# Kernel optimization log

Measured on AMD Instinct MI355X. Metric: run time of the kernel, lower is better.

Reference implementation:

```python
"""One inference step (DEPTH layers) of a hybrid parallel-branch decoder trunk.

Each layer (sandwich-normalised, NoPE):
  h = RMSNorm(x)
  [q | k | v | B | C | u | gate_logits] = h @ w_in          (one combined input projection)
  attention branch: sliding-window (128) GQA with learned per-head sinks -> @ w_attn_o (to D_MODEL)
  conv branch:      B * conv3(C * u) (causal depthwise width-3)      -> @ w_conv_o (to D_MODEL)
  merged = sigmoid(g_attn) * attn_branch + sigmoid(g_conv) * conv_branch
  x = x + RMSNorm(merged @ w_out)
  x = x + RMSNorm(W_down relu(W_up RMSNorm(x))^2)

Inputs:
  x_prompt   (BATCH, SEQ, D_MODEL)          positions 0..SEQ-1
  x_sample   (DEC_BATCH, DEC_SEQ, D_MODEL)  positions PAST_LEN..PAST_LEN+DEC_SEQ-1
  cache_k    (DEPTH, DEC_BATCH, CACHE_LEN, N_KV_HEADS, HEAD_DIM)  keys of the last CACHE_LEN positions
  cache_v    (DEPTH, DEC_BATCH, CACHE_LEN, N_KV_HEADS, HEAD_DIM)
  state_conv (DEPTH, DEC_BATCH, CONV_WIDTH-1, CONV_DIM)           last 2 conv-input rows
  weights stacked along a leading DEPTH axis.
Returns the tuple:
  (y_prompt (BATCH, SEQ, D_MODEL),
   y_sample (DEC_BATCH, DEC_SEQ, D_MODEL),
   new_k_prompt (DEPTH, BATCH, CACHE_LEN, N_KV_HEADS, HEAD_DIM),
   new_v_prompt (DEPTH, BATCH, CACHE_LEN, N_KV_HEADS, HEAD_DIM),
   new_conv_prompt (DEPTH, BATCH, CONV_WIDTH-1, CONV_DIM),
   new_k_sample (DEPTH, DEC_BATCH, CACHE_LEN, N_KV_HEADS, HEAD_DIM),
   new_v_sample (DEPTH, DEC_BATCH, CACHE_LEN, N_KV_HEADS, HEAD_DIM),
   new_conv_sample (DEPTH, DEC_BATCH, CONV_WIDTH-1, CONV_DIM))
"""
import jax, jax.numpy as jnp
from jax import lax

D_MODEL = 1024
BATCH = 8
SEQ = 2048
DEPTH = 2
DEC_BATCH = 128
DEC_SEQ = 8
PAST_LEN = 8192

HEAD_DIM = 64
N_HEADS = 8
N_KV_HEADS = 2
GROUP = N_HEADS // N_KV_HEADS
ATTN_DIM = N_HEADS * HEAD_DIM
KV_DIM = N_KV_HEADS * HEAD_DIM
WINDOW = 128
BLOCK = WINDOW
CONV_DIM = D_MODEL // 2
CONV_WIDTH = 3
D_FF = 4 * D_MODEL
N_BRANCH = 2
IN_DIM = ATTN_DIM + 2 * KV_DIM + 3 * CONV_DIM + N_BRANCH * D_MODEL
CACHE_LEN = min(WINDOW, PAST_LEN)
EPS = 1e-6


def rms_norm(x, g):
    xf = x.astype(jnp.float32)
    y = xf * lax.rsqrt(jnp.mean(xf * xf, axis=-1, keepdims=True) + EPS)
    return (y * g.astype(jnp.float32)).astype(x.dtype)


def split_projection(z):
    outs = []
    off = 0
    for width in (ATTN_DIM, KV_DIM, KV_DIM, CONV_DIM, CONV_DIM, CONV_DIM, N_BRANCH * D_MODEL):
        outs.append(z[..., off:off + width])
        off += width
    return outs


def attend(q, k, v, mask, sinks):
    s = jnp.einsum('...qkgd,...skd->...kgqs', q, k).astype(jnp.float32) * (HEAD_DIM ** -0.5)
    s = jnp.where(mask, s, -jnp.inf)
    sink = jnp.broadcast_to(sinks.astype(jnp.float32)[:, :, None, None], s.shape[:-1] + (1,))
    p = jax.nn.softmax(jnp.concatenate([s, sink], axis=-1), axis=-1)[..., :-1]
    return jnp.einsum('...kgqs,...skd->...qkgd', p.astype(v.dtype), v)


def window_attention_prompt(q, k, v, sinks):
    n, s = q.shape[:2]
    nb = s // BLOCK
    qb = q.reshape(n, nb, BLOCK, N_KV_HEADS, GROUP, HEAD_DIM)

    def with_prev(t):
        tb = t.reshape(n, nb, BLOCK, N_KV_HEADS, HEAD_DIM)
        prev = jnp.pad(tb[:, :-1], ((0, 0), (1, 0), (0, 0), (0, 0), (0, 0)))
        return jnp.concatenate([prev, tb], axis=2)

    kk, vv = with_prev(k), with_prev(v)
    rel = jnp.arange(BLOCK)[:, None] + BLOCK - jnp.arange(2 * BLOCK)[None, :]
    band = (rel >= 0) & (rel < WINDOW)
    kpos = (jnp.arange(nb)[:, None] - 1) * BLOCK + jnp.arange(2 * BLOCK)[None, :]
    mask = (band[None] & (kpos >= 0)[:, None, :])[:, None, None]
    o = attend(qb, kk, vv, mask, sinks)
    return o.reshape(n, s, ATTN_DIM)


def window_attention_sample(q, k_new, v_new, k_buf, v_buf, sinks):
    n, t = q.shape[:2]
    l = k_buf.shape[1]
    kk = jnp.concatenate([k_buf, k_new], axis=1)
    vv = jnp.concatenate([v_buf, v_new], axis=1)
    rel = (l + jnp.arange(t))[:, None] - jnp.arange(l + t)[None, :]
    mask = (rel >= 0) & (rel < WINDOW)
    o = attend(q, kk, vv, mask, sinks)
    return o.reshape(n, t, ATTN_DIM), kk[:, t:], vv[:, t:]


def causal_short_conv(u, u_prev, w):
    t = u.shape[1]
    up = jnp.concatenate([u_prev, u], axis=1)
    z = w[0] * up[:, 0:t]
    for i in range(1, CONV_WIDTH):
        z = z + w[i] * up[:, i:i + t]
    return z, up[:, up.shape[1] - (CONV_WIDTH - 1):]


def decoder_layer(x, buf_k, buf_v, buf_conv, g_mix_pre, g_mix_post, g_mlp_pre, g_mlp_post,
                  w_in, attn_sinks, conv_w, w_attn_o, w_conv_o, w_out, w_up, w_down):
    n, t, _ = x.shape
    h = rms_norm(x, g_mix_pre)
    q, k, v, b_gate, c_gate, u_in, gate_logits = split_projection(h @ w_in)
    q = q.reshape(n, t, N_KV_HEADS, GROUP, HEAD_DIM)
    k = k.reshape(n, t, N_KV_HEADS, HEAD_DIM)
    v = v.reshape(n, t, N_KV_HEADS, HEAD_DIM)
    sinks = attn_sinks.reshape(N_KV_HEADS, GROUP)
    u = c_gate * u_in
    if buf_k is None:
        attn = window_attention_prompt(q, k, v, sinks)
        new_k = k[:, t - CACHE_LEN:]
        new_v = v[:, t - CACHE_LEN:]
        conv_prev = jnp.zeros((n, CONV_WIDTH - 1, CONV_DIM), u.dtype)
    else:
        attn, new_k, new_v = window_attention_sample(q, k, v, buf_k, buf_v, sinks)
        conv_prev = buf_conv
    z, new_conv = causal_short_conv(u, conv_prev, conv_w)
    attn_branch = attn @ w_attn_o
    conv_branch = (b_gate * z) @ w_conv_o
    gates = jax.nn.sigmoid(gate_logits).reshape(n, t, N_BRANCH, D_MODEL)
    mixed = (gates[..., 0, :] * attn_branch + gates[..., 1, :] * conv_branch) @ w_out
    x = x + rms_norm(mixed, g_mix_post)
    hm = rms_norm(x, g_mlp_pre)
    ff = jnp.square(jax.nn.relu(hm @ w_up)) @ w_down
    x = x + rms_norm(ff, g_mlp_post)
    return x, new_k, new_v, new_conv


def setup_inputs(seed: int = 0) -> dict:
    key = jax.random.key(seed)
    ks = jax.random.split(key, 20)
    f32 = jnp.float32

    def nrm(k, shape, scale):
        return jax.random.normal(k, shape, f32) * scale

    def gain(k):
        return 1.0 + 0.01 * jax.random.normal(k, (DEPTH, D_MODEL), f32)

    return {
        'x_prompt': nrm(ks[0], (BATCH, SEQ, D_MODEL), 1.0),
        'x_sample': nrm(ks[1], (DEC_BATCH, DEC_SEQ, D_MODEL), 1.0),
        'cache_k': nrm(ks[2], (DEPTH, DEC_BATCH, CACHE_LEN, N_KV_HEADS, HEAD_DIM), 1.0),
        'cache_v': nrm(ks[3], (DEPTH, DEC_BATCH, CACHE_LEN, N_KV_HEADS, HEAD_DIM), 1.0),
        'state_conv': nrm(ks[4], (DEPTH, DEC_BATCH, CONV_WIDTH - 1, CONV_DIM), 1.0),
        'g_mix_pre': gain(ks[5]),
        'g_mix_post': gain(ks[6]),
        'g_mlp_pre': gain(ks[7]),
        'g_mlp_post': gain(ks[8]),
        'w_in': nrm(ks[9], (DEPTH, D_MODEL, IN_DIM), D_MODEL ** -0.5),
        'attn_sinks': nrm(ks[10], (DEPTH, N_HEADS), 0.5),
        'conv_w': nrm(ks[11], (DEPTH, CONV_WIDTH, CONV_DIM), CONV_WIDTH ** -0.5),
        'w_attn_o': nrm(ks[12], (DEPTH, ATTN_DIM, D_MODEL), ATTN_DIM ** -0.5),
        'w_conv_o': nrm(ks[13], (DEPTH, CONV_DIM, D_MODEL), CONV_DIM ** -0.5),
        'w_out': nrm(ks[14], (DEPTH, D_MODEL, D_MODEL), D_MODEL ** -0.5),
        'w_up': nrm(ks[15], (DEPTH, D_MODEL, D_FF), D_MODEL ** -0.5),
        'w_down': nrm(ks[16], (DEPTH, D_FF, D_MODEL), D_FF ** -0.5),
    }


def reference(x_prompt, x_sample, cache_k, cache_v, state_conv, g_mix_pre, g_mix_post,
              g_mlp_pre, g_mlp_post, w_in, attn_sinks, conv_w, w_attn_o, w_conv_o, w_out,
              w_up, w_down):
    yp, ys = x_prompt, x_sample
    kp, vp, cp, kd, vd, cd = [], [], [], [], [], []
    for l in range(DEPTH):
        params = (g_mix_pre[l], g_mix_post[l], g_mlp_pre[l], g_mlp_post[l], w_in[l],
                  attn_sinks[l], conv_w[l], w_attn_o[l], w_conv_o[l], w_out[l], w_up[l], w_down[l])
        yp, nk, nv, nc = decoder_layer(yp, None, None, None, *params)
        kp.append(nk); vp.append(nv); cp.append(nc)
        ys, nk, nv, nc = decoder_layer(ys, cache_k[l], cache_v[l], state_conv[l], *params)
        kd.append(nk); vd.append(nv); cd.append(nc)
    new_k_prompt = jnp.stack(kp)
    new_v_prompt = jnp.stack(vp)
    new_conv_prompt = jnp.stack(cp)
    new_k_sample = jnp.stack(kd)
    new_v_sample = jnp.stack(vd)
    new_conv_sample = jnp.stack(cd)
    return (yp, ys, new_k_prompt, new_v_prompt, new_conv_prompt, new_k_sample, new_v_sample, new_conv_sample)
```

## Files before the change

kernel.hip:

```cpp
#include <hip/hip_runtime.h>
#include <hip/hip_cooperative_groups.h>
#include <cstdio>
#include <cstdint>
namespace cg = cooperative_groups;
namespace pg8 {
#define PG8_LAS __attribute__((address_space(3)))
typedef unsigned short bf16_t;
typedef short bf16x8 __attribute__((ext_vector_type(8)));
typedef float f32x4 __attribute__((ext_vector_type(4)));
typedef unsigned u32x4 __attribute__((ext_vector_type(4)));
constexpr int BM = 256, BK = 64, HALF = 128, HTB = HALF * BK * 2  , STAGE_BYTES = 8 * HTB, NXCD = 8, WGM = 8;

__host__ __device__ __forceinline__ int lds_byte(int r, int c) { const int st = (r >> 4) * 2 + (c >> 5), rr = r & 15, cc = c & 31, ob = rr * 64 + cc * 2; return st * 1024 + (ob ^ (((ob >> 9) & 1) << 5)); }
__host__ __device__ __forceinline__ void stage_rc(int b, int& R, int& C) { const int st = b / 1024, sb = b % 1024, swz = sb ^ (((sb >> 9) & 1) << 5); R = (st >> 1) * 16 + swz / 64; C = (st & 1) * 32 + (swz % 64) / 2; }
__host__ __device__ __forceinline__ int perm32(int rho) { const int n = rho >> 4, i = rho & 15; return 8 * (i >> 2) + 4 * n + (i & 3); }

struct Unit { int pm, pn, pa, pb, w; };
struct Gemm { const bf16_t* A; const bf16_t* Bt; int M, N, K; };

struct StaticOrder {
    int nM, nN, nwg, G, c;
    __host__ __device__ void init(int M, int N, int G_, int c_) { nM = M / BM; nN = N / BM; nwg = nM * nN; G = G_; c = c_; }
    __host__ __device__ bool next(int i, Unit& u) const {
        const long L = (long)i * G + c; if (L >= nwg) return false;
        int wgid = (int)L; { const int q = nwg / NXCD, r = nwg % NXCD, xcd = wgid % NXCD, off = wgid / NXCD; wgid = (xcd < r ? xcd * (q + 1) : r * (q + 1) + (xcd - r) * q) + off; }
        const int nig = WGM * nN, gid = wgid / nig, fm = gid * WGM, gsz = (nM - fm) < WGM ? (nM - fm) : WGM;
        u.pm = fm + ((wgid % nig) % gsz); u.pn = (wgid % nig) / gsz; u.pa = u.pm; u.pb = u.pn; u.w = 0; return true;
    }
    __device__ __forceinline__ void a_ready(const Unit&) const {}
    __device__ __forceinline__ void done(const Unit&) const {}
};
__device__ __forceinline__ unsigned cvt_pk_bf16(float lo, float hi) { unsigned r; asm volatile("v_cvt_pk_bf16_f32 %0, %1, %2" : "=v"(r) : "v"(lo), "v"(hi)); return r; }
template <class Epi, class Sched, bool ALIGN_EPI = false, bool SP2 = false>
__device__ __forceinline__ void gemm_phase(PG8_LAS unsigned char* lds, const Gemm g, const Sched& S, const Epi& E) {
    int tid_ = threadIdx.x; asm volatile("" : "+v"(tid_));
    const int tid = tid_, wid = __builtin_amdgcn_readfirstlane(tid >> 6), lane = tid & 63, wr = wid >> 2, wc = wid & 3, fr = lane & 15, fq = lane >> 4;
    const int K = g.K, nt = K / BK;
    unsigned voffA[2], voffB[2];
#pragma unroll
    for (int i = 0; i < 2; ++i) { int R, C; stage_rc(tid * 16 + i * 8192, R, C); const int Rb = Epi::PERM ? ((R & ~31) + perm32(R & 31)) : R;
        voffA[i] = (unsigned)(R * K + C) * 2u; voffB[i] = (unsigned)(Rb * K + C) * 2u; }
    const size_t kstep = (size_t)(BK * 2);
    const size_t hstep = (size_t)HALF * K * 2;
    const size_t tstep = 2 * hstep;
    const unsigned ldsw = (unsigned)wid * 1024u;
    const int aoff = lds_byte(wr * 64 + fr, fq * 8), boff = lds_byte(wc * 32 + fr, fq * 8);
#define PG8_SA(b, h) (((b) * 2 + (h)) * HTB)
#define PG8_SB(b, h) ((4 + (b) * 2 + (h)) * HTB)
#define PG8_STAGE(bufoff, gbase, voff) do { _Pragma("unroll") for (int _i = 0; _i < 2; ++_i) \
        __builtin_amdgcn_global_load_lds((const unsigned*)((const char*)(gbase) + (voff)[_i]), (PG8_LAS unsigned*)(lds + (bufoff) + ldsw + _i * 8192), 16, 0, 0); } while (0)
#define PG8_LDA(dst, b, h) do { _Pragma("unroll") for (int m = 0; m < 4; ++m) _Pragma("unroll") for (int k = 0; k < 2; ++k) dst[m][k] = *(const PG8_LAS bf16x8*)(lds + PG8_SA(b, h) + aoff + m * 2048 + k * 1024); } while (0)
#define PG8_LDB(dst, b, h) do { _Pragma("unroll") for (int n = 0; n < 2; ++n) _Pragma("unroll") for (int k = 0; k < 2; ++k) dst[n][k] = *(const PG8_LAS bf16x8*)(lds + PG8_SB(b, h) + boff + n * 2048 + k * 1024); } while (0)
#define PG8_MMA(ai, bj, At, Bt) do { __builtin_amdgcn_s_setprio(1); _Pragma("unroll") for (int m = 0; m < 4; ++m) _Pragma("unroll") for (int n = 0; n < 2; ++n) _Pragma("unroll") for (int k = 0; k < 2; ++k) \
        acc[ai][bj][m][n] = __builtin_amdgcn_mfma_f32_16x16x32_bf16(Bt[n][k], At[m][k], acc[ai][bj][m][n], 0, 0, 0); __builtin_amdgcn_s_setprio(0); } while (0)
#define PG8_WAIT_V(n) asm volatile("s_waitcnt vmcnt(" #n ")" ::: "memory")
#define PG8_WAIT_L(n) asm volatile("s_waitcnt lgkmcnt(" #n ")" ::: "memory")
#define PG8_BAR __builtin_amdgcn_s_barrier()
#define PG8_SCHED __builtin_amdgcn_sched_barrier(0)
    Unit cur, nxt; int ui = 0;
    if (!S.next(0, cur)) return;
    f32x4 acc[2][2][4][2];
#pragma unroll
    for (int a = 0; a < 2; ++a)
#pragma unroll
        for (int b = 0; b < 2; ++b)
#pragma unroll
            for (int m = 0; m < 4; ++m)
#pragma unroll
                for (int n = 0; n < 2; ++n) acc[a][b][m][n] = (f32x4){0.f, 0.f, 0.f, 0.f};
    bf16x8 At[4][2], B0[2][2], B1[2][2];
    const char* cA = (const char*)g.A + (size_t)cur.pa * tstep; const char* cB = (const char*)g.Bt + (size_t)cur.pb * tstep;
    S.a_ready(cur);
    if constexpr (SP2) {
        PG8_STAGE(PG8_SB(0, 0), cB, voffB); PG8_STAGE(PG8_SB(0, 1), cB + hstep, voffB); PG8_STAGE(PG8_SA(0, 0), cA, voffA); PG8_STAGE(PG8_SA(0, 1), cA + hstep, voffA);
        if (wr == 1) PG8_BAR;
        PG8_WAIT_V(2); PG8_BAR;
        PG8_STAGE(PG8_SB(1, 0), cB + kstep, voffB); PG8_STAGE(PG8_SA(1, 0), cA + kstep, voffA); PG8_STAGE(PG8_SB(1, 1), cB + hstep + kstep, voffB);
        PG8_WAIT_V(6); PG8_BAR;
    } else {
        PG8_STAGE(PG8_SB(0, 0), cB, voffB); PG8_STAGE(PG8_SA(0, 0), cA, voffA); PG8_STAGE(PG8_SB(0, 1), cB + hstep, voffB); PG8_STAGE(PG8_SA(0, 1), cA + hstep, voffA);
        if (wr == 1) PG8_BAR;
        PG8_WAIT_V(4); PG8_BAR;
        PG8_STAGE(PG8_SB(1, 0), cB + kstep, voffB); PG8_STAGE(PG8_SA(1, 0), cA + kstep, voffA); PG8_STAGE(PG8_SB(1, 1), cB + hstep + kstep, voffB);
        PG8_WAIT_V(6); PG8_BAR;
    }
    for (;;) {
        const bool has_next = S.next(ui + 1, nxt);
        const char* nA = has_next ? (const char*)g.A + (size_t)nxt.pa * tstep : cA; const char* nB = has_next ? (const char*)g.Bt + (size_t)nxt.pb * tstep : cB;
        for (int t = 0; t < nt; t += 2) {
            const bool last = (t == nt - 2);
            const char* a1 = cA + (size_t)(t + 1) * kstep;
            const char* a2 = last ? nA : cA + (size_t)(t + 2) * kstep; const char* b2 = last ? nB : cB + (size_t)(t + 2) * kstep;
            const char* a3 = a2 + kstep; const char* b3 = b2 + kstep;
            if (last && has_next) S.a_ready(nxt);
            if constexpr (SP2) {
            PG8_LDB(B0, 0, 0); PG8_LDB(B1, 0, 1); PG8_SCHED; PG8_LDA(At, 0, 0); PG8_STAGE(PG8_SA(1, 1), a1 + hstep, voffA);
            PG8_WAIT_V(8); PG8_WAIT_L(0); PG8_BAR; PG8_MMA(0, 0, At, B0); PG8_MMA(0, 1, At, B1); PG8_BAR; PG8_SCHED;
            PG8_LDA(At, 0, 1); PG8_STAGE(PG8_SB(0, 0), b2, voffB); PG8_STAGE(PG8_SB(0, 1), b2 + hstep, voffB); PG8_STAGE(PG8_SA(0, 0), a2, voffA);
            PG8_WAIT_V(8); PG8_WAIT_L(0); PG8_BAR; PG8_MMA(1, 0, At, B0); PG8_MMA(1, 1, At, B1); PG8_BAR; PG8_SCHED;
            PG8_LDB(B0, 1, 0); PG8_LDB(B1, 1, 1); PG8_SCHED; PG8_LDA(At, 1, 0); PG8_STAGE(PG8_SA(0, 1), a2 + hstep, voffA);
            PG8_WAIT_V(8); PG8_WAIT_L(0); PG8_BAR; PG8_MMA(0, 0, At, B0); PG8_MMA(0, 1, At, B1); PG8_BAR; PG8_SCHED;
            PG8_LDA(At, 1, 1); PG8_STAGE(PG8_SB(1, 0), b3, voffB); PG8_STAGE(PG8_SB(1, 1), b3 + hstep, voffB); PG8_STAGE(PG8_SA(1, 0), a3, voffA);
            PG8_WAIT_V(8); PG8_WAIT_L(0); PG8_BAR; PG8_MMA(1, 0, At, B0); PG8_MMA(1, 1, At, B1); PG8_BAR; PG8_SCHED;
            } else {
            PG8_LDB(B0, 0, 0); PG8_SCHED; PG8_LDA(At, 0, 0); PG8_STAGE(PG8_SA(1, 1), a1 + hstep, voffA);
            PG8_WAIT_L(8); PG8_BAR; PG8_WAIT_L(0); PG8_MMA(0, 0, At, B0); PG8_BAR; PG8_SCHED;
            PG8_LDB(B1, 0, 1); PG8_STAGE(PG8_SB(0, 0), b2, voffB);
            PG8_BAR; PG8_WAIT_L(0); PG8_MMA(0, 1, At, B1); PG8_BAR;
            PG8_LDA(At, 0, 1); PG8_STAGE(PG8_SA(0, 0), a2, voffA);
            PG8_BAR; PG8_WAIT_L(0); PG8_MMA(1, 0, At, B0); PG8_BAR; PG8_SCHED;
            PG8_STAGE(PG8_SB(0, 1), b2 + hstep, voffB);
            PG8_WAIT_V(6); PG8_BAR; PG8_MMA(1, 1, At, B1); PG8_BAR;
            PG8_LDB(B0, 1, 0); PG8_SCHED; PG8_LDA(At, 1, 0); PG8_STAGE(PG8_SA(0, 1), a2 + hstep, voffA);
// ... 17 lines not shown
                for (int m = 0; m < 4; ++m)
#pragma unroll
                    for (int n = 0; n < 2; ++n) acc[a][b][m][n] = (f32x4){0.f, 0.f, 0.f, 0.f};
        cur = nxt; cA = nA; cB = nB; ++ui;
        if constexpr (ALIGN_EPI) { if (wr == 1) PG8_BAR; }
    }
    PG8_WAIT_V(0);
    if constexpr (!ALIGN_EPI) { if (wr == 0) PG8_BAR; }
    PG8_BAR;
    if constexpr (Epi::AFTER_DRAIN) { E.fused(acc, cur, wr, wc, fr, fq, lds, wid, lane); S.done(cur); }
#undef PG8_SA
#undef PG8_SB
#undef PG8_STAGE
#undef PG8_LDA
#undef PG8_LDB
#undef PG8_MMA
#undef PG8_WAIT_V
#undef PG8_WAIT_L
#undef PG8_BAR
#undef PG8_SCHED
}
}
#define LAS __attribute__((address_space(3)))
typedef unsigned short bf16_t;
typedef short bf16x8 __attribute__((ext_vector_type(8)));
typedef float f32x4 __attribute__((ext_vector_type(4)));
typedef unsigned u32x4 __attribute__((ext_vector_type(4)));
typedef unsigned u32x2 __attribute__((ext_vector_type(2)));

constexpr int DM = 1024, NBATCH = 8, SEQ = 2048, DEPTH = 2, DBATCH = 128, DSEQ = 8;
constexpr int MP = NBATCH * SEQ, MS = DBATCH * DSEQ, M = MP + MS;
constexpr int IN_DIM = 4352, ATT = 512, CD = 512, FF = 4096;
constexpr int ZP = IN_DIM;
constexpr int ZQ = 0, ZK = 512, ZV = 640, ZB = 768, ZC = 1280, ZU = 1792, ZGA = 2304;
constexpr float EPS = 1e-6f;
constexpr float LOG2E = 1.4426950408889634f;

constexpr size_t O_Y = 0;
constexpr size_t O_KP = (size_t)M * DM;
constexpr size_t O_VP = O_KP + 2 * 8 * 128 * 128;
constexpr size_t O_CP = O_VP + 2 * 8 * 128 * 128;
constexpr size_t O_KS = O_CP + 2 * 8 * 2 * 512;
constexpr size_t O_VS = O_KS + (size_t)2 * 128 * 128 * 128;
constexpr size_t O_CS = O_VS + (size_t)2 * 128 * 128 * 128;

constexpr size_t MiB = 1u << 20;
constexpr size_t WS_R = 0;
constexpr size_t WS_BAR = 512 * 1024;
constexpr size_t WS_W = 1 * MiB;
constexpr size_t W_IN = 0, W_BR = W_IN + (size_t)IN_DIM * DM, W_OUT = W_BR + (size_t)2048 * 512, W_UP = W_OUT + (size_t)DM * DM, W_DN = W_UP + (size_t)FF * DM, W_END = W_DN + (size_t)DM * FF;
constexpr size_t WS_Z = 30 * MiB;
constexpr size_t WS_S1 = 175 * MiB;
constexpr size_t WS_S2 = 209 * MiB;
constexpr size_t WS_END = 243 * MiB;
static_assert(WS_W + W_END * 2 <= WS_Z && WS_Z + (size_t)M * ZP * 2 <= WS_S1 && WS_S1 + (size_t)M * DM * 2 <= WS_S2 && WS_S2 + (size_t)M * DM * 2 <= WS_END, "ws map");

constexpr int LDS_BYTES = 147456;
constexpr int NTHREADS = 512, NWAVES = 8;

__device__ __forceinline__ float bf2f(unsigned b) { return __uint_as_float(b << 16); }
__device__ __forceinline__ unsigned pk2(float lo, float hi) { return pg8::cvt_pk_bf16(lo, hi); }
__device__ __forceinline__ float wave_sum(float v) {
#pragma unroll
    for (int o = 1; o < 64; o <<= 1) v += __shfl_xor(v, o);
    return v;
}
__device__ __forceinline__ void unpack8(const u32x4 v, float (&f)[8]) {
    f[0] = bf2f(v.x & 0xffffu); f[1] = __uint_as_float(v.x & 0xffff0000u); f[2] = bf2f(v.y & 0xffffu); f[3] = __uint_as_float(v.y & 0xffff0000u);
    f[4] = bf2f(v.z & 0xffffu); f[5] = __uint_as_float(v.z & 0xffff0000u); f[6] = bf2f(v.w & 0xffffu); f[7] = __uint_as_float(v.w & 0xffff0000u);
}
__device__ __forceinline__ u32x4 pack8(const float (&f)[8]) { u32x4 w; w.x = pk2(f[0], f[1]); w.y = pk2(f[2], f[3]); w.z = pk2(f[4], f[5]); w.w = pk2(f[6], f[7]); return w; }
__device__ __forceinline__ float sigmoidf_fast(float x) { return __builtin_amdgcn_rcpf(1.0f + __builtin_amdgcn_exp2f(-x * LOG2E)); }

template <int MODE> struct Epi {
    static constexpr bool PERM = true, AFTER_DRAIN = false;
    bf16_t* O; int ldc; const float* r; const bf16_t* Z;
    __device__ __forceinline__ void operator()(const f32x4 (&acc)[2][2][4][2], const pg8::Unit& u, int wr, int wc, int fr, int fq) const {
        const int row0 = u.pm * 256 + wr * 64 + fr, col0 = u.pn * 256 + wc * 32 + 8 * fq;
#pragma unroll
        for (int ai = 0; ai < 2; ++ai)
#pragma unroll
            for (int m = 0; m < 4; ++m) {
                const int row = row0 + ai * 128 + m * 16;
                float rs = 1.f;
                if (MODE == 1 || MODE == 6) rs = r[row];
#pragma unroll
                for (int bj = 0; bj < 2; ++bj) {
                    const int col = col0 + bj * 128;
                    const f32x4 a0 = acc[ai][bj][m][0], a1 = acc[ai][bj][m][1];
                    float v[8] = {a0[0], a0[1], a0[2], a0[3], a1[0], a1[1], a1[2], a1[3]};
                    bf16_t* dst = O + (size_t)row * ldc + col;
                    if (MODE == 1) {
#pragma unroll
                        for (int e = 0; e < 8; ++e) v[e] *= rs;
                        if (u.pn >= 9) {
#pragma unroll
                            for (int e = 0; e < 8; ++e) v[e] = sigmoidf_fast(v[e]);
                        }
                    } else if (MODE == 3) {
                        float gt[8]; unpack8(*(const u32x4*)(Z + (size_t)row * ZP + ZGA + u.w * 1024 + col), gt);
#pragma unroll
                        for (int e = 0; e < 8; ++e) v[e] *= gt[e];
                        if (u.w == 1) { float t[8]; unpack8(*(const u32x4*)dst, t);
#pragma unroll
                            for (int e = 0; e < 8; ++e) v[e] += t[e]; }
                    } else if (MODE == 6) {
#pragma unroll
                        for (int e = 0; e < 8; ++e) { const float q = fmaxf(v[e] * rs, 0.f); v[e] = q * q; }
                    }
                    *(u32x4*)dst = pack8(v);
                }
            }
    }
};

struct PairOrder {
    pg8::StaticOrder so; int nMt;
    __device__ void init(int M_, int N_, int G_, int c_) { so.init(M_, N_, G_, c_); nMt = M_ / 256; }
    __device__ bool next(int i, pg8::Unit& u) const { if (!so.next(i >> 1, u)) return false; u.w = i & 1; u.pa = u.w * nMt + u.pm; u.pb = u.w * so.nN + u.pn; return true; }
    __device__ __forceinline__ void a_ready(const pg8::Unit&) const {}
    __device__ __forceinline__ void done(const pg8::Unit&) const {}
};

__device__ __forceinline__ void transpose_item(const float* W, const float* gk, int K, int N, bf16_t* WT, int row_off, LAS float* scr, int item, int lane) {
    const int nblk = N / 32, kb = item / nblk, nb = item % nblk, k0 = 64 * kb, n0 = 32 * nb;
#pragma unroll 8
    for (int i = 0; i < 32; ++i) { const int kk = 2 * i + (lane >> 5); float w = W[(size_t)(k0 + kk) * N + n0 + (lane & 31)]; if (gk) w *= gk[k0 + kk]; scr[kk * 33 + (lane & 31)] = w; }
    asm volatile("s_waitcnt lgkmcnt(0)" ::: "memory");
    const int c = lane & 7;
#pragma unroll
    for (int j = 0; j < 4; ++j) { const int n = (lane >> 3) + 8 * j; const LAS float* s = scr + (8 * c) * 33 + n;
        u32x4 o; o.x = pk2(s[0 * 33], s[1 * 33]); o.y = pk2(s[2 * 33], s[3 * 33]); o.z = pk2(s[4 * 33], s[5 * 33]); o.w = pk2(s[6 * 33], s[7 * 33]);
        *(u32x4*)(WT + (size_t)(row_off + n0 + n) * K + k0 + 8 * c) = o; }
    asm volatile("s_waitcnt lgkmcnt(0)" ::: "memory");
}
struct Args { const float* in[17]; float* out; unsigned char* ws; };

__device__ __forceinline__ void convert_weights(const Args& a, int l, bf16_t* Wb, LAS unsigned char* lds, int gw, int NGW, int wave, int lane) {
    LAS float* scr = (LAS float*)(lds + wave * 16384);
    constexpr int I_IN = 16 * 136, I_AO = 8 * 32, I_CO = 8 * 32, I_OUT = 16 * 32, I_UP = 16 * 128, I_DN = 64 * 32;
    constexpr int NITEMS = I_IN + I_AO + I_CO + I_OUT + I_UP + I_DN;
    const float* w_in = a.in[9] + (size_t)l * DM * IN_DIM; const float* w_ao = a.in[12] + (size_t)l * ATT * DM; const float* w_co = a.in[13] + (size_t)l * CD * DM;
// ... 2 lines not shown
    for (int it = gw; it < NITEMS; it += NGW) {
        int r = it;
        if (r < I_IN) { transpose_item(w_in, g_pre, DM, IN_DIM, Wb + W_IN, 0, scr, r, lane); continue; } r -= I_IN;
        if (r < I_AO) { transpose_item(w_ao, nullptr, ATT, DM, Wb + W_BR, 0, scr, r, lane); continue; } r -= I_AO;
        if (r < I_CO) { transpose_item(w_co, nullptr, CD, DM, Wb + W_BR, 1024, scr, r, lane); continue; } r -= I_CO;
        if (r < I_OUT) { transpose_item(w_out, nullptr, DM, DM, Wb + W_OUT, 0, scr, r, lane); continue; } r -= I_OUT;
        if (r < I_UP) { transpose_item(w_up, g_mlp, DM, FF, Wb + W_UP, 0, scr, r, lane); continue; } r -= I_UP;
        transpose_item(w_dn, nullptr, FF, DM, Wb + W_DN, 0, scr, r, lane);
    }
}

__device__ __forceinline__ void rows_prologue(const float* xp, const float* xs, bf16_t* xb, float* r, int gw, int NGW, int lane) {
    for (int row = gw; row < M; row += NGW) {
        const float* xr = (row < MP) ? xp + (size_t)row * DM : xs + (size_t)(row - MP) * DM;
        f32x4 v[4]; float ss = 0.f;
#pragma unroll
        for (int j = 0; j < 4; ++j) { v[j] = *(const f32x4*)(xr + 4 * lane + 256 * j); ss += (v[j][0] * v[j][0] + v[j][1] * v[j][1]) + (v[j][2] * v[j][2] + v[j][3] * v[j][3]); }
        ss = wave_sum(ss);
#pragma unroll
        for (int j = 0; j < 4; ++j) { u32x2 w; w.x = pk2(v[j][0], v[j][1]); w.y = pk2(v[j][2], v[j][3]); *(u32x2*)(xb + (size_t)row * DM + 4 * lane + 256 * j) = w; }
        if (lane == 0) r[row] = 1.0f / sqrtf(ss * (1.0f / DM) + EPS);
    }
}
__device__ __forceinline__ void rows_residual(const bf16_t* src, const float* xin_p, const float* xin_s, const float* g, float* xout, bf16_t* xb, float* r, int gw, int NGW, int lane) {
    f32x4 gv[4];
#pragma unroll
    for (int j = 0; j < 4; ++j) gv[j] = *(const f32x4*)(g + 4 * lane + 256 * j);
    for (int row = gw; row < M; row += NGW) {
        const float* xr = (row < MP) ? xin_p + (size_t)row * DM : xin_s + (size_t)(row - MP) * DM;
        f32x4 s[4], x[4]; float ss = 0.f;
#pragma unroll
        for (int j = 0; j < 4; ++j) { const u32x2 w = *(const u32x2*)(src + (size_t)row * DM + 4 * lane + 256 * j); x[j] = *(const f32x4*)(xr + 4 * lane + 256 * j);
            s[j][0] = bf2f(w.x & 0xffffu); s[j][1] = __uint_as_float(w.x & 0xffff0000u); s[j][2] = bf2f(w.y & 0xffffu); s[j][3] = __uint_as_float(w.y & 0xffff0000u);
            ss += (s[j][0] * s[j][0] + s[j][1] * s[j][1]) + (s[j][2] * s[j][2] + s[j][3] * s[j][3]); }
        ss = wave_sum(ss);
        const float rm = 1.0f / sqrtf(ss * (1.0f / DM) + EPS);
        float s2 = 0.f;
#pragma unroll
        for (int j = 0; j < 4; ++j) { x[j] = x[j] + s[j] * rm * gv[j]; s2 += (x[j][0] * x[j][0] + x[j][1] * x[j][1]) + (x[j][2] * x[j][2] + x[j][3] * x[j][3]); }
        s2 = wave_sum(s2);
#pragma unroll
        for (int j = 0; j < 4; ++j) { *(f32x4*)(xout + (size_t)row * DM + 4 * lane + 256 * j) = x[j];
            u32x2 w; w.x = pk2(x[j][0], x[j][1]); w.y = pk2(x[j][2], x[j][3]); *(u32x2*)(xb + (size_t)row * DM + 4 * lane + 256 * j) = w; }
        if (lane == 0) r[row] = 1.0f / sqrtf(s2 * (1.0f / DM) + EPS);
    }
}

constexpr int KS_STRIDE = 72, VT_STRIDE = 264;
constexpr int VT_OFF = 256 * KS_STRIDE * 2;
constexpr float SC_L2 = 0.125f * LOG2E;

template <bool SAMPLE>
__device__ __forceinline__ void attn_qtile(const LAS unsigned char* lds, const bf16_t* Z, bf16_t* AO, int qrow, int head, int iq, int tb, bool has_prev, float sink_l2, int lane) {
    const int q = lane & 15, g = lane >> 4;
    const bf16x8 qf0 = *(const bf16x8*)(Z + (size_t)qrow * ZP + ZQ + head * 64 + 8 * g);
    const bf16x8 qf1 = *(const bf16x8*)(Z + (size_t)qrow * ZP + ZQ + head * 64 + 32 + 8 * g);
    f32x4 s[10];
    const LAS unsigned char* kbase = lds + ((tb * 16 + q) * KS_STRIDE + 8 * g) * 2;
#pragma unroll
    for (int t = 0; t < 10; ++t) {
        const bf16x8 a0 = *(const LAS bf16x8*)(kbase + t * 16 * KS_STRIDE * 2);
        const bf16x8 a1 = *(const LAS bf16x8*)(kbase + t * 16 * KS_STRIDE * 2 + 64);
        f32x4 z = {0.f, 0.f, 0.f, 0.f};
        z = __builtin_amdgcn_mfma_f32_16x16x32_bf16(a0, qf0, z, 0, 0, 0);
        z = __builtin_amdgcn_mfma_f32_16x16x32_bf16(a1, qf1, z, 0, 0, 0);
        s[t] = z;
    }
    float mx = sink_l2;
#pragma unroll
    for (int t = 0; t < 10; ++t)
#pragma unroll
        for (int j = 0; j < 4; ++j) {
            const int kk = (tb + t) * 16 + 4 * g + j;
            bool vis = (kk > iq) && (kk <= iq + 128);
            if (!SAMPLE) vis = vis && (has_prev || kk >= 128);
            const float v = vis ? s[t][j] * SC_L2 : -INFINITY;
            s[t][j] = v; mx = fmaxf(mx, v);
        }
    mx = fmaxf(mx, __shfl_xor(mx, 16)); mx = fmaxf(mx, __shfl_xor(mx, 32));
    float sum = 0.f;
#pragma unroll
    for (int t = 0; t < 10; ++t)
#pragma unroll
        for (int j = 0; j < 4; ++j) { const float p = __builtin_amdgcn_exp2f(s[t][j] - mx); s[t][j] = p; sum += p; }
    sum += __shfl_xor(sum, 16); sum += __shfl_xor(sum, 32);
    sum += __builtin_amdgcn_exp2f(sink_l2 - mx);
    const float inv = 1.0f / sum;
    bf16x8 pf[5];
#pragma unroll
    for (int c = 0; c < 5; ++c) {
        u32x4 w; w.x = pk2(s[2 * c][0] * inv, s[2 * c][1] * inv); w.y = pk2(s[2 * c][2] * inv, s[2 * c][3] * inv);
        w.z = pk2(s[2 * c + 1][0] * inv, s[2 * c + 1][1] * inv); w.w = pk2(s[2 * c + 1][2] * inv, s[2 * c + 1][3] * inv);
        pf[c] = __builtin_bit_cast(bf16x8, w);
    }
    f32x4 o[4];
#pragma unroll
    for (int dt = 0; dt < 4; ++dt) o[dt] = (f32x4){0.f, 0.f, 0.f, 0.f};
    const LAS unsigned char* vbase = lds + VT_OFF + (q * VT_STRIDE + tb * 16 + 4 * g) * 2;
#pragma unroll
    for (int c = 0; c < 5; ++c)
#pragma unroll
// ... 172 lines not shown
        __builtin_amdgcn_s_waitcnt(0);
        unsigned nloc = b.st[0], nx = b.st[1];
        if (nloc == 0u) { xcd_barrier_complete(bar, b.x, nloc, nx); b.st[0] = nloc; b.st[1] = nx; }
        const unsigned old = xb_add(&bar[XB_XSUB(b.x)], 1u);
        const unsigned gen = old / nloc;
        if (old + 1u == (gen + 1u) * nloc) {
            __builtin_amdgcn_fence(__ATOMIC_RELEASE, "agent");
            asm volatile("s_waitcnt vmcnt(0)" ::: "memory");
            const unsigned og = xb_add(&bar[XB_TOP], 1u);
            const unsigned tg = og / nx;
            if (og + 1u == (tg + 1u) * nx) xb_add(&bar[XB_TOPGEN], 1u);
            else XB_SPIN(xb_ld(&bar[XB_TOPGEN]) == tg, bar);
            __builtin_amdgcn_fence(__ATOMIC_ACQUIRE, "agent");
            xb_add(&bar[XB_XGEN(b.x)], 1u);
            asm volatile("s_waitcnt vmcnt(0)" ::: "memory");
        } else {
            XB_SPIN(xb_ld(&bar[XB_XGEN(b.x)]) == gen, bar);
            __builtin_amdgcn_fence(__ATOMIC_ACQUIRE, "agent");
            asm volatile("s_waitcnt vmcnt(0)" ::: "memory");
        }
    }
    __syncthreads();
}
__global__ void __launch_bounds__(NTHREADS, 2) fwd_megakernel(Args a) {
    extern __shared__ __attribute__((aligned(16))) unsigned char lds_raw[];
    LAS unsigned char* lds = (LAS unsigned char*)lds_raw;
    cg::grid_group grid = cg::this_grid();
    const int G = gridDim.x, bx = blockIdx.x, NGW = G * NWAVES;
#define FRESH() int tid = threadIdx.x; asm volatile("" : "+v"(tid)); const int lane = tid & 63, wave = __builtin_amdgcn_readfirstlane(tid >> 6), gw = bx * NWAVES + wave; (void)lane; (void)gw
    unsigned char* ws = a.ws;
    float* R = (float*)(ws + WS_R);
    bf16_t* Wb = (bf16_t*)(ws + WS_W);
    bf16_t* Z = (bf16_t*)(ws + WS_Z);
    bf16_t* S1 = (bf16_t*)(ws + WS_S1);
    bf16_t* S2 = (bf16_t*)(ws + WS_S2);
    float* Y = a.out + O_Y;

    unsigned* barw = (unsigned*)(ws + WS_BAR);
    volatile LAS unsigned* bst = (volatile LAS unsigned*)(lds + 131072 + 64);
    { FRESH(); if (tid < 2) bst[tid] = 0u;
      if (bx == 0) for (int i = tid; i < XCD_BAR_WORDS; i += NTHREADS) __hip_atomic_store(barw + i, 0u, RLX_AGENT);
      convert_weights(a, 0, Wb, lds, gw, NGW, wave, lane);
      rows_prologue(a.in[0], a.in[1], S2, R, gw, NGW, lane); }
    grid.sync();
    const XcdBarrier xbar = xcd_barrier_post(barw, bst);
#define GSYNC() xcd_barrier(xbar)

#pragma unroll 1
    for (int l = 0; l < DEPTH; ++l) {
#ifndef PHM
#define PHM 0xff
#endif
        if (PHM & 1) {
            pg8::Gemm g{S2, Wb + W_IN, M, IN_DIM, DM}; pg8::StaticOrder S; S.init(M, IN_DIM, G, bx);
            Epi<1> E{Z, ZP, R, Z};
            pg8::gemm_phase<Epi<1>, pg8::StaticOrder, true, true>(lds, g, S, E);
        }
        GSYNC();
        if (PHM & 2) {
            FRESH();
            for (int u = bx; u < NBATCH * 16 * 2; u += G) attn_prompt_unit(a, l, u, Z, S1, lds, tid, wave, lane);
            for (int u = bx; u < DBATCH * 2; u += G) attn_sample_unit(a, l, u, Z, S1, lds, tid, wave, lane);
            conv_phase(a, l, Z, S1 + (size_t)M * ATT, bx * NTHREADS + tid, G * NTHREADS);
        }
        GSYNC();
        if (PHM & 4) {
            pg8::Gemm g{S1, Wb + W_BR, 2 * M, 2048, 512}; PairOrder S; S.init(M, DM, G, bx);
            Epi<3> E{S2, DM, R, Z};
            pg8::gemm_phase<Epi<3>, PairOrder, true, true>(lds, g, S, E);
        }
        GSYNC();
        if (PHM & 8) {
            pg8::Gemm g{S2, Wb + W_OUT, M, DM, DM}; pg8::StaticOrder S; S.init(M, DM, G, bx);
            Epi<4> E{S1, DM, R, Z};
            pg8::gemm_phase<Epi<4>, pg8::StaticOrder, true, true>(lds, g, S, E);
        }
        GSYNC();
        { FRESH(); rows_residual(S1, l == 0 ? a.in[0] : Y, l == 0 ? a.in[1] : Y + (size_t)MP * DM, a.in[6] + l * DM, Y, S2, R, gw, NGW, lane); }
        GSYNC();
        if (PHM & 16) {
            pg8::Gemm g{S2, Wb + W_UP, M, FF, DM}; pg8::StaticOrder S; S.init(M, FF, G, bx);
            Epi<6> E{Z, FF, R, Z};
            pg8::gemm_phase<Epi<6>, pg8::StaticOrder, true, true>(lds, g, S, E);
        }
        GSYNC();
        if (PHM & 32) {
            pg8::Gemm g{Z, Wb + W_DN, M, DM, FF}; pg8::StaticOrder S; S.init(M, DM, G, bx);
            Epi<4> E{S1, DM, R, Z};
            pg8::gemm_phase<Epi<4>, pg8::StaticOrder, true, true>(lds, g, S, E);
        }
        GSYNC();
        { FRESH(); rows_residual(S1, Y, Y + (size_t)MP * DM, a.in[8] + l * DM, Y, S2, R, gw, NGW, lane);
          if (l + 1 < DEPTH) convert_weights(a, l + 1, Wb, lds, gw, NGW, wave, lane); }
        if (l + 1 < DEPTH) GSYNC();
    }
}

extern "C" void kernel_launch(void* const* d_in, const int* in_sizes, int n_in, void* d_out, int out_size, void* d_ws, size_t ws_size, hipStream_t stream) {
    static int grid = 0;
    if (grid == 0) {
        if (n_in != 17 || ws_size < WS_END) { fprintf(stderr, "kernel_launch: unexpected n_in %d / ws_size %zu (need %zu)\n", n_in, ws_size, (size_t)WS_END); grid = -1; return; }
        int dev = 0, cus = 0, per_cu = 0;
        hipGetDevice(&dev);
        hipDeviceGetAttribute(&cus, hipDeviceAttributeMultiprocessorCount, dev);
        if (hipFuncSetAttribute((const void*)fwd_megakernel, hipFuncAttributeMaxDynamicSharedMemorySize, LDS_BYTES) != hipSuccess) fprintf(stderr, "kernel_launch: hipFuncSetAttribute failed\n");
        if (hipOccupancyMaxActiveBlocksPerMultiprocessor(&per_cu, (const void*)fwd_megakernel, NTHREADS, LDS_BYTES) != hipSuccess || per_cu < 1) { fprintf(stderr, "kernel_launch: occupancy query gave %d\n", per_cu); per_cu = 1; }
        (void)hipGetLastError();
        grid = cus * per_cu;
    }
    if (grid < 0) return;
    Args a{};
    for (int i = 0; i < 17; ++i) a.in[i] = (const float*)d_in[i];
    a.out = (float*)d_out; a.ws = (unsigned char*)d_ws;
    void* args[] = {&a};
    hipError_t e = hipLaunchCooperativeKernel((const void*)fwd_megakernel, dim3(grid), dim3(NTHREADS), args, LDS_BYTES, stream);
// ... 3 lines not shown
```

Baseline: 1.611 ms.

## Split-K the sample rows of the out and down GEMMs; restructure the branch-GEMM order

For the small decode (sample) row block, the w_out and w_down GEMMs are split along K into 8 slices. Each slice writes fp32 partials to scratch, and rows_residual sums them before the norm. This spreads the tail tiles over more workgroups. PairOrder now handles the sample tiles of the branch GEMM separately, writing each branch to a separate buffer. It also adds cheaper attention masking folded into the score loop, reloads pointers from kernarg to reduce register pressure, and uses a compiler bf16 pack. The cost is extra fp32 partial traffic and reduction work, plus more complex scheduling and buffer aliasing.

```diff
diff --git a/kernel.hip b/kernel.hip
--- a/kernel.hip
+++ b/kernel.hip
@@ -15,17 +15,17 @@
 __host__ __device__ __forceinline__ void stage_rc(int b, int& R, int& C) { const int st = b / 1024, sb = b % 1024, swz = sb ^ (((sb >> 9) & 1) << 5); R = (st >> 1) * 16 + swz / 64; C = (st & 1) * 32 + (swz % 64) / 2; }
 __host__ __device__ __forceinline__ int perm32(int rho) { const int n = rho >> 4, i = rho & 15; return 8 * (i >> 2) + 4 * n + (i & 3); }
 
-struct Unit { int pm, pn, pa, pb, w; };
+struct Unit { int pm, pn, pa, pb, w, koff, nt; };
 struct Gemm { const bf16_t* A; const bf16_t* Bt; int M, N, K; };
 
 struct StaticOrder {
     int nM, nN, nwg, G, c;
-    __host__ __device__ void init(int M, int N, int G_, int c_) { nM = M / BM; nN = N / BM; nwg = nM * nN; G = G_; c = c_; }
-    __host__ __device__ bool next(int i, Unit& u) const {
+    __host__ __device__ __forceinline__ void init(int M, int N, int G_, int c_) { nM = M / BM; nN = N / BM; nwg = nM * nN; G = G_; c = c_; }
+    __host__ __device__ __forceinline__ bool next(int i, Unit& u) const {
         const long L = (long)i * G + c; if (L >= nwg) return false;
         int wgid = (int)L; { const int q = nwg / NXCD, r = nwg % NXCD, xcd = wgid % NXCD, off = wgid / NXCD; wgid = (xcd < r ? xcd * (q + 1) : r * (q + 1) + (xcd - r) * q) + off; }
         const int nig = WGM * nN, gid = wgid / nig, fm = gid * WGM, gsz = (nM - fm) < WGM ? (nM - fm) : WGM;
-        u.pm = fm + ((wgid % nig) % gsz); u.pn = (wgid % nig) / gsz; u.pa = u.pm; u.pb = u.pn; u.w = 0; return true;
+        u.pm = fm + ((wgid % nig) % gsz); u.pn = (wgid % nig) / gsz; u.pa = u.pm; u.pb = u.pn; u.w = 0; u.koff = 0; u.nt = 0; return true;
     }
     __device__ __forceinline__ void a_ready(const Unit&) const {}
     __device__ __forceinline__ void done(const Unit&) const {}
@@ -69,7 +69,7 @@
 #pragma unroll
                 for (int n = 0; n < 2; ++n) acc[a][b][m][n] = (f32x4){0.f, 0.f, 0.f, 0.f};
     bf16x8 At[4][2], B0[2][2], B1[2][2];
-    const char* cA = (const char*)g.A + (size_t)cur.pa * tstep; const char* cB = (const char*)g.Bt + (size_t)cur.pb * tstep;
+    const char* cA = (const char*)g.A + (size_t)cur.pa * tstep + cur.koff; const char* cB = (const char*)g.Bt + (size_t)cur.pb * tstep + cur.koff;
     S.a_ready(cur);
     if constexpr (SP2) {
         PG8_STAGE(PG8_SB(0, 0), cB, voffB); PG8_STAGE(PG8_SB(0, 1), cB + hstep, voffB); PG8_STAGE(PG8_SA(0, 0), cA, voffA); PG8_STAGE(PG8_SA(0, 1), cA + hstep, voffA);
@@ -86,9 +86,10 @@
     }
     for (;;) {
         const bool has_next = S.next(ui + 1, nxt);
-        const char* nA = has_next ? (const char*)g.A + (size_t)nxt.pa * tstep : cA; const char* nB = has_next ? (const char*)g.Bt + (size_t)nxt.pb * tstep : cB;
-        for (int t = 0; t < nt; t += 2) {
-            const bool last = (t == nt - 2);
+        const char* nA = has_next ? (const char*)g.A + (size_t)nxt.pa * tstep + nxt.koff : cA; const char* nB = has_next ? (const char*)g.Bt + (size_t)nxt.pb * tstep + nxt.koff : cB;
+        const int unt = cur.nt ? cur.nt : nt;
+        for (int t = 0; t < unt; t += 2) {
+            const bool last = (t == unt - 2);
             const char* a1 = cA + (size_t)(t + 1) * kstep;
             const char* a2 = last ? nA : cA + (size_t)(t + 2) * kstep; const char* b2 = last ? nB : cB + (size_t)(t + 2) * kstep;
             const char* a3 = a2 + kstep; const char* b3 = b2 + kstep;
@@ -152,6 +153,7 @@
 }
 }
 #define LAS __attribute__((address_space(3)))
+#define CAS __attribute__((address_space(4)))
 typedef unsigned short bf16_t;
 typedef short bf16x8 __attribute__((ext_vector_type(8)));
 typedef float f32x4 __attribute__((ext_vector_type(4)));
@@ -177,19 +179,21 @@
 constexpr size_t MiB = 1u << 20;
 constexpr size_t WS_R = 0;
 constexpr size_t WS_BAR = 512 * 1024;
-constexpr size_t WS_W = 1 * MiB;
+constexpr size_t WS_W = 3 * MiB;
 constexpr size_t W_IN = 0, W_BR = W_IN + (size_t)IN_DIM * DM, W_OUT = W_BR + (size_t)2048 * 512, W_UP = W_OUT + (size_t)DM * DM, W_DN = W_UP + (size_t)FF * DM, W_END = W_DN + (size_t)DM * FF;
-constexpr size_t WS_Z = 30 * MiB;
-constexpr size_t WS_S1 = 175 * MiB;
-constexpr size_t WS_S2 = 209 * MiB;
-constexpr size_t WS_END = 243 * MiB;
-static_assert(WS_W + W_END * 2 <= WS_Z && WS_Z + (size_t)M * ZP * 2 <= WS_S1 && WS_S1 + (size_t)M * DM * 2 <= WS_S2 && WS_S2 + (size_t)M * DM * 2 <= WS_END, "ws map");
+constexpr size_t WS_Z = 32 * MiB;
+constexpr size_t WS_S1 = 177 * MiB;
+constexpr size_t WS_S2 = 211 * MiB;
+constexpr size_t WS_END = 247 * MiB;
+constexpr int NSL = 8;
+static_assert(WS_W + W_END * 2 <= WS_Z && WS_Z + (size_t)M * ZP * 2 <= WS_S1 && WS_S1 + (size_t)M * DM * 2 <= WS_S2 && WS_S2 + (size_t)(M + 1024) * DM * 2 <= WS_END, "ws map");
 
 constexpr int LDS_BYTES = 147456;
 constexpr int NTHREADS = 512, NWAVES = 8;
 
 __device__ __forceinline__ float bf2f(unsigned b) { return __uint_as_float(b << 16); }
-__device__ __forceinline__ unsigned pk2(float lo, float hi) { return pg8::cvt_pk_bf16(lo, hi); }
+typedef float f32x2_t __attribute__((ext_vector_type(2))); typedef __bf16 bf16x2_t __attribute__((ext_vector_type(2)));
+__device__ __forceinline__ unsigned pk2(float lo, float hi) { const f32x2_t v = {lo, hi}; const bf16x2_t b = __builtin_convertvector(v, bf16x2_t); return __builtin_bit_cast(unsigned, b); }
 __device__ __forceinline__ float wave_sum(float v) {
 #pragma unroll
     for (int o = 1; o < 64; o <<= 1) v += __shfl_xor(v, o);
@@ -204,7 +208,7 @@
 
 template <int MODE> struct Epi {
     static constexpr bool PERM = true, AFTER_DRAIN = false;
-    bf16_t* O; int ldc; const float* r; const bf16_t* Z;
+    bf16_t* O; int ldc; const float* r; const bf16_t* Z; float* part;
     __device__ __forceinline__ void operator()(const f32x4 (&acc)[2][2][4][2], const pg8::Unit& u, int wr, int wc, int fr, int fq) const {
         const int row0 = u.pm * 256 + wr * 64 + fr, col0 = u.pn * 256 + wc * 32 + 8 * fq;
 #pragma unroll
@@ -219,7 +223,10 @@
                     const int col = col0 + bj * 128;
                     const f32x4 a0 = acc[ai][bj][m][0], a1 = acc[ai][bj][m][1];
                     float v[8] = {a0[0], a0[1], a0[2], a0[3], a1[0], a1[1], a1[2], a1[3]};
-                    bf16_t* dst = O + (size_t)row * ldc + col;
+                    if (MODE == 4 && u.pm >= MP / 256) {
+                        float* pd = part + ((size_t)u.w * MS + (row - MP)) * DM + col;
+                        *(f32x4*)pd = a0; *(f32x4*)(pd + 4) = a1; continue; }
+                    bf16_t* dst = O + (size_t)(row + ((MODE == 3 && u.pm >= MP / 256) ? u.w * MS : 0)) * ldc + col;
                     if (MODE == 1) {
 #pragma unroll
                         for (int e = 0; e < 8; ++e) v[e] *= rs;
@@ -231,7 +238,7 @@
                         float gt[8]; unpack8(*(const u32x4*)(Z + (size_t)row * ZP + ZGA + u.w * 1024 + col), gt);
 #pragma unroll
                         for (int e = 0; e < 8; ++e) v[e] *= gt[e];
-                        if (u.w == 1) { float t[8]; unpack8(*(const u32x4*)dst, t);
+                        if (u.w == 1 && u.pm < MP / 256) { float t[8]; unpack8(*(const u32x4*)dst, t);
 #pragma unroll
                             for (int e = 0; e < 8; ++e) v[e] += t[e]; }
                     } else if (MODE == 6) {
@@ -245,9 +252,29 @@
 };
 
 struct PairOrder {
-    pg8::StaticOrder so; int nMt;
-    __device__ void init(int M_, int N_, int G_, int c_) { so.init(M_, N_, G_, c_); nMt = M_ / 256; }
-    __device__ bool next(int i, pg8::Unit& u) const { if (!so.next(i >> 1, u)) return false; u.w = i & 1; u.pa = u.w * nMt + u.pm; u.pb = u.w * so.nN + u.pn; return true; }
+    pg8::StaticOrder so; int c;
+    __device__ __forceinline__ void init(int G_, int c_) { so.init(MP, DM, G_, c_); c = c_; }
+    __device__ __forceinline__ bool next(int i, pg8::Unit& u) const {
+        const int np = (so.nwg - c + so.G - 1) / so.G;
+        pg8::Unit t; t.pm = 0; t.pn = 0; t.pa = 0; t.pb = 0; t.w = 0; t.koff = 0; t.nt = 0;
+        bool ok;
+        if (i < 2 * np) { ok = so.next(i >> 1, t); t.w = i & 1; }
+        else { const int j = (i - 2 * np) * so.G + c; ok = j < 32; t.pm = MP / 256 + ((j >> 3) & 3); t.pn = (j >> 1) & 3; t.w = j & 1; }
+        t.koff = 0; t.nt = 0; t.pa = t.w * (M / 256) + t.pm; t.pb = t.w * 4 + t.pn; u = t; return ok; }
+    __device__ __forceinline__ void a_ready(const pg8::Unit&) const {}
+    __device__ __forceinline__ void done(const pg8::Unit&) const {}
+};
+struct SliceOrder {
+    pg8::StaticOrder so; int c, ntl, wrapk;
+    __device__ __forceinline__ void init(int G_, int c_, int ntl_, int wrapk_) { so.init(MP, DM, G_, c_); c = c_; ntl = ntl_; wrapk = wrapk_; }
+    __device__ __forceinline__ bool next(int i, pg8::Unit& u) const {
+        const int nsl = (c < 16 * NSL) ? (16 * NSL - c + so.G - 1) / so.G : 0;
+        pg8::Unit t; t.pm = 0; t.pn = 0; t.pa = 0; t.pb = 0; t.w = 0; t.koff = 0; t.nt = 0;
+        bool ok;
+        if (i < nsl) { const int j = i * so.G + c, tile = j / NSL, s = j % NSL, kt0 = s * ntl, src = kt0 / wrapk; ok = true;
+            t.pm = MP / 256 + (tile >> 2); t.pn = tile & 3; t.w = s; t.pa = MP / 256 + src * 4 + (tile >> 2); t.pb = t.pn; t.koff = (kt0 % wrapk) * 128; t.nt = ntl; }
+        else ok = so.next(i - nsl, t);
+        u = t; return ok; }
     __device__ __forceinline__ void a_ready(const pg8::Unit&) const {}
     __device__ __forceinline__ void done(const pg8::Unit&) const {}
 };
@@ -296,7 +323,7 @@
         if (lane == 0) r[row] = 1.0f / sqrtf(ss * (1.0f / DM) + EPS);
     }
 }
-__device__ __forceinline__ void rows_residual(const bf16_t* src, const float* xin_p, const float* xin_s, const float* g, float* xout, bf16_t* xb, float* r, int gw, int NGW, int lane) {
+__device__ __forceinline__ void rows_residual(const bf16_t* src, const float* part, const float* xin_p, const float* xin_s, const float* g, float* xout, bf16_t* xb, float* r, int gw, int NGW, int lane) {
     f32x4 gv[4];
 #pragma unroll
     for (int j = 0; j < 4; ++j) gv[j] = *(const f32x4*)(g + 4 * lane + 256 * j);
@@ -304,8 +331,12 @@
         const float* xr = (row < MP) ? xin_p + (size_t)row * DM : xin_s + (size_t)(row - MP) * DM;
         f32x4 s[4], x[4]; float ss = 0.f;
 #pragma unroll
-        for (int j = 0; j < 4; ++j) { const u32x2 w = *(const u32x2*)(src + (size_t)row * DM + 4 * lane + 256 * j); x[j] = *(const f32x4*)(xr + 4 * lane + 256 * j);
-            s[j][0] = bf2f(w.x & 0xffffu); s[j][1] = __uint_as_float(w.x & 0xffff0000u); s[j][2] = bf2f(w.y & 0xffffu); s[j][3] = __uint_as_float(w.y & 0xffff0000u);
+        for (int j = 0; j < 4; ++j) { x[j] = *(const f32x4*)(xr + 4 * lane + 256 * j);
+            if (row < MP) { const u32x2 w = *(const u32x2*)(src + (size_t)row * DM + 4 * lane + 256 * j);
+                s[j][0] = bf2f(w.x & 0xffffu); s[j][1] = __uint_as_float(w.x & 0xffff0000u); s[j][2] = bf2f(w.y & 0xffffu); s[j][3] = __uint_as_float(w.y & 0xffff0000u); }
+            else { const float* pp = part + (size_t)(row - MP) * DM + 4 * lane + 256 * j; s[j] = *(const f32x4*)pp;
+#pragma unroll
+                for (int q = 1; q < NSL; ++q) s[j] += *(const f32x4*)(pp + (size_t)q * MS * DM); }
             ss += (s[j][0] * s[j][0] + s[j][1] * s[j][1]) + (s[j][2] * s[j][2] + s[j][3] * s[j][3]); }
         ss = wave_sum(ss);
         const float rm = 1.0f / sqrtf(ss * (1.0f / DM) + EPS);
@@ -331,6 +362,10 @@
     const bf16x8 qf1 = *(const bf16x8*)(Z + (size_t)qrow * ZP + ZQ + head * 64 + 32 + 8 * g);
     f32x4 s[10];
     const LAS unsigned char* kbase = lds + ((tb * 16 + q) * KS_STRIDE + 8 * g) * 2;
+    const int lo1 = (!SAMPLE && !has_prev && iq < 127) ? 128 : iq + 1;
+    const unsigned span = (unsigned)(iq + 128 - lo1);
+    const int d0 = tb * 16 + 4 * g - lo1;
+    float mx = sink_l2;
 #pragma unroll
     for (int t = 0; t < 10; ++t) {
         const bf16x8 a0 = *(const LAS bf16x8*)(kbase + t * 16 * KS_STRIDE * 2);
@@ -338,19 +373,14 @@
         f32x4 z = {0.f, 0.f, 0.f, 0.f};
         z = __builtin_amdgcn_mfma_f32_16x16x32_bf16(a0, qf0, z, 0, 0, 0);
         z = __builtin_amdgcn_mfma_f32_16x16x32_bf16(a1, qf1, z, 0, 0, 0);
+#pragma unroll
+        for (int j = 0; j < 4; ++j) {
+            const bool vis = (unsigned)(d0 + t * 16 + j) <= span;
+            const float v = vis ? z[j] * SC_L2 : -INFINITY;
+            z[j] = v; mx = fmaxf(mx, v);
+        }
         s[t] = z;
     }
-    float mx = sink_l2;
-#pragma unroll
-    for (int t = 0; t < 10; ++t)
-#pragma unroll
-        for (int j = 0; j < 4; ++j) {
-            const int kk = (tb + t) * 16 + 4 * g + j;
-            bool vis = (kk > iq) && (kk <= iq + 128);
-            if (!SAMPLE) vis = vis && (has_prev || kk >= 128);
-            const float v = vis ? s[t][j] * SC_L2 : -INFINITY;
-            s[t][j] = v; mx = fmaxf(mx, v);
-        }
     mx = fmaxf(mx, __shfl_xor(mx, 16)); mx = fmaxf(mx, __shfl_xor(mx, 32));
     float sum = 0.f;
 #pragma unroll
@@ -569,75 +599,89 @@
     }
     __syncthreads();
 }
-__global__ void __launch_bounds__(NTHREADS, 2) fwd_megakernel(Args a) {
+__device__ __forceinline__ Args fresh_args() {
+#if defined(__HIP_DEVICE_COMPILE__)
+    const CAS unsigned long long* p = (const CAS unsigned long long*)__builtin_amdgcn_kernarg_segment_ptr(); asm volatile("" : "+s"(p));
+    Args a;
+#pragma unroll
+    for (int i = 0; i < 17; ++i) a.in[i] = (const float*)p[i];
+    a.out = (float*)p[17]; a.ws = (unsigned char*)p[18];
+    return a;
+#else
+    return Args{};
+#endif
+}
+__global__ void __launch_bounds__(NTHREADS, 2) fwd_megakernel(Args a_unused) {
     extern __shared__ __attribute__((aligned(16))) unsigned char lds_raw[];
     LAS unsigned char* lds = (LAS unsigned char*)lds_raw;
     cg::grid_group grid = cg::this_grid();
     const int G = gridDim.x, bx = blockIdx.x, NGW = G * NWAVES;
 #define FRESH() int tid = threadIdx.x; asm volatile("" : "+v"(tid)); const int lane = tid & 63, wave = __builtin_amdgcn_readfirstlane(tid >> 6), gw = bx * NWAVES + wave; (void)lane; (void)gw
-    unsigned char* ws = a.ws;
-    float* R = (float*)(ws + WS_R);
-    bf16_t* Wb = (bf16_t*)(ws + WS_W);
-    bf16_t* Z = (bf16_t*)(ws + WS_Z);
-    bf16_t* S1 = (bf16_t*)(ws + WS_S1);
-    bf16_t* S2 = (bf16_t*)(ws + WS_S2);
-    float* Y = a.out + O_Y;
-
-    unsigned* barw = (unsigned*)(ws + WS_BAR);
+#define PTRS() const Args a = fresh_args(); unsigned char* ws = a.ws; \
+    float* R = (float*)(ws + WS_R); bf16_t* Wb = (bf16_t*)(ws + WS_W); bf16_t* Z = (bf16_t*)(ws + WS_Z); bf16_t* S1 = (bf16_t*)(ws + WS_S1); bf16_t* S2 = (bf16_t*)(ws + WS_S2); float* Y = a.out + O_Y; \
+    (void)R; (void)Wb; (void)Z; (void)S1; (void)S2; (void)Y
+
     volatile LAS unsigned* bst = (volatile LAS unsigned*)(lds + 131072 + 64);
-    { FRESH(); if (tid < 2) bst[tid] = 0u;
+    { FRESH(); PTRS(); unsigned* barw = (unsigned*)(ws + WS_BAR);
+      if (tid < 2) bst[tid] = 0u;
       if (bx == 0) for (int i = tid; i < XCD_BAR_WORDS; i += NTHREADS) __hip_atomic_store(barw + i, 0u, RLX_AGENT);
       convert_weights(a, 0, Wb, lds, gw, NGW, wave, lane);
       rows_prologue(a.in[0], a.in[1], S2, R, gw, NGW, lane); }
     grid.sync();
-    const XcdBarrier xbar = xcd_barrier_post(barw, bst);
-#define GSYNC() xcd_barrier(xbar)
-
-#pragma unroll 1
-    for (int l = 0; l < DEPTH; ++l) {
+    XcdBarrier xbar;
+    { PTRS(); xbar = xcd_barrier_post((unsigned*)(ws + WS_BAR), bst); }
+#define GSYNC() do { XcdBarrier xb_ = xbar; asm volatile("" : "+s"(xb_.bar), "+s"(xb_.x)); xcd_barrier(xb_); } while (0)
 #ifndef PHM
 #define PHM 0xff
 #endif
+
+#pragma unroll 1
+    for (int l = 0; l < DEPTH; ++l) {
         if (PHM & 1) {
-            pg8::Gemm g{S2, Wb + W_IN, M, IN_DIM, DM}; pg8::StaticOrder S; S.init(M, IN_DIM, G, bx);
-            Epi<1> E{Z, ZP, R, Z};
+            PTRS();
+            pg8::Gemm g{l == 0 ? S2 : S1, Wb + W_IN, M, IN_DIM, DM}; pg8::StaticOrder S; S.init(M, IN_DIM, G, bx);
+            Epi<1> E{Z, ZP, R, Z, nullptr};
             pg8::gemm_phase<Epi<1>, pg8::StaticOrder, true, true>(lds, g, S, E);
         }
         GSYNC();
         if (PHM & 2) {
-            FRESH();
+            FRESH(); PTRS();
             for (int u = bx; u < NBATCH * 16 * 2; u += G) attn_prompt_unit(a, l, u, Z, S1, lds, tid, wave, lane);
             for (int u = bx; u < DBATCH * 2; u += G) attn_sample_unit(a, l, u, Z, S1, lds, tid, wave, lane);
             conv_phase(a, l, Z, S1 + (size_t)M * ATT, bx * NTHREADS + tid, G * NTHREADS);
         }
         GSYNC();
         if (PHM & 4) {
-            pg8::Gemm g{S1, Wb + W_BR, 2 * M, 2048, 512}; PairOrder S; S.init(M, DM, G, bx);
-            Epi<3> E{S2, DM, R, Z};
+            PTRS();
+            pg8::Gemm g{S1, Wb + W_BR, 2 * M, 2048, 512}; PairOrder S; S.init(G, bx);
+            Epi<3> E{S2, DM, R, Z, nullptr};
             pg8::gemm_phase<Epi<3>, PairOrder, true, true>(lds, g, S, E);
         }
         GSYNC();
         if (PHM & 8) {
-            pg8::Gemm g{S2, Wb + W_OUT, M, DM, DM}; pg8::StaticOrder S; S.init(M, DM, G, bx);
-            Epi<4> E{S1, DM, R, Z};
-            pg8::gemm_phase<Epi<4>, pg8::StaticOrder, true, true>(lds, g, S, E);
+            PTRS();
+            pg8::Gemm g{S2, Wb + W_OUT, M, DM, DM}; SliceOrder S; S.init(G, bx, 32 / NSL, 16);
+            Epi<4> E{S1, DM, R, Z, (float*)Z};
+            pg8::gemm_phase<Epi<4>, SliceOrder, true, true>(lds, g, S, E);
         }
         GSYNC();
-        { FRESH(); rows_residual(S1, l == 0 ? a.in[0] : Y, l == 0 ? a.in[1] : Y + (size_t)MP * DM, a.in[6] + l * DM, Y, S2, R, gw, NGW, lane); }
+        { FRESH(); PTRS(); rows_residual(S1, (const float*)Z, l == 0 ? a.in[0] : Y, l == 0 ? a.in[1] : Y + (size_t)MP * DM, a.in[6] + l * DM, Y, S2, R, gw, NGW, lane); }
         GSYNC();
         if (PHM & 16) {
+            PTRS();
             pg8::Gemm g{S2, Wb + W_UP, M, FF, DM}; pg8::StaticOrder S; S.init(M, FF, G, bx);
-            Epi<6> E{Z, FF, R, Z};
+            Epi<6> E{Z, FF, R, Z, nullptr};
             pg8::gemm_phase<Epi<6>, pg8::StaticOrder, true, true>(lds, g, S, E);
         }
         GSYNC();
         if (PHM & 32) {
-            pg8::Gemm g{Z, Wb + W_DN, M, DM, FF}; pg8::StaticOrder S; S.init(M, DM, G, bx);
-            Epi<4> E{S1, DM, R, Z};
-            pg8::gemm_phase<Epi<4>, pg8::StaticOrder, true, true>(lds, g, S, E);
+            PTRS();
+            pg8::Gemm g{Z, Wb + W_DN, M, DM, FF}; SliceOrder S; S.init(G, bx, 64 / NSL, 64);
+            Epi<4> E{S1, DM, R, Z, (float*)S2};
+            pg8::gemm_phase<Epi<4>, SliceOrder, true, true>(lds, g, S, E);
         }
         GSYNC();
-        { FRESH(); rows_residual(S1, Y, Y + (size_t)MP * DM, a.in[8] + l * DM, Y, S2, R, gw, NGW, lane);
+        { FRESH(); PTRS(); rows_residual(S1, (const float*)S2, Y, Y + (size_t)MP * DM, a.in[8] + l * DM, Y, S1, R, gw, NGW, lane);
           if (l + 1 < DEPTH) convert_weights(a, l + 1, Wb, lds, gw, NGW, wave, lane); }
         if (l + 1 < DEPTH) GSYNC();
     }
```

Measured after the change: 1.552 ms. -3.7%, faster.
